# Performance work log

Measured on AMD Instinct MI355X. Metric: run time of the kernel, lower is better.

## Reference

```python
import jax, jax.numpy as jnp
from jax import lax

D_MODEL = 1024
BATCH = 4
SEQ = 4096
DEPTH = 1
DEC_BATCH = 128
DEC_SEQ = 8
PAST_LEN = 16384

LRU_WIDTH = D_MODEL
LRU_BLOCKS = 16
LRU_BLOCK = LRU_WIDTH // LRU_BLOCKS
CONV_WIDTH = 4
LRU_C = 8.0
N_HEADS = 16
N_KV_HEADS = 4
HEAD_DIM = 64
GROUP = N_HEADS // N_KV_HEADS
Q_WIDTH = N_HEADS * HEAD_DIM
KV_WIDTH = N_KV_HEADS * HEAD_DIM
WINDOW = 128
ATTN_BLOCK = 128
PEER_HEADS = 8
N_KEYS = 128
N_EXPERTS = N_KEYS * N_KEYS
KEY_DIM = 128
PEER_TOPK = 16
N_ACTIVE = PEER_HEADS * PEER_TOPK
PEER_CHUNK = 128
IN_SPLITS = (LRU_WIDTH, LRU_WIDTH, Q_WIDTH, KV_WIDTH, KV_WIDTH, D_MODEL, D_MODEL)
IN_COLS = LRU_WIDTH * 2 + Q_WIDTH + KV_WIDTH * 2 + D_MODEL * 2
EPS = 1e-6
NEG_INF = -1e30


def _rmsnorm(x, g):
    xf = x.astype(jnp.float32)
    y = xf * lax.rsqrt(jnp.mean(xf * xf, axis=-1, keepdims=True) + EPS)
    return (y * g.astype(jnp.float32)).astype(x.dtype)


def _split_in(z):
    parts, start = [], 0
    for w in IN_SPLITS:
        parts.append(z[..., start:start + w])
        start += w
    return parts


def _alibi_slopes():
    return 2.0 ** (-8.0 * jnp.arange(1, N_HEADS + 1, dtype=jnp.float32) / N_HEADS)


def _causal_conv(xr, buf, w, b):
    T = xr.shape[1]
    full = jnp.concatenate([buf.astype(xr.dtype), xr], axis=1)
    y = sum(full[:, j:j + T] * w[j] for j in range(CONV_WIDTH)) + b
    return y, full[:, -(CONV_WIDTH - 1):]


def _lin_combine(left, right):
    a1, b1 = left
    a2, b2 = right
    return a1 * a2, a2 * b1 + b2


def _rglru(xc, h0, w_a, b_a, w_x, b_x, lam):
    B, T, C = xc.shape
    xb = xc.reshape(B, T, LRU_BLOCKS, LRU_BLOCK)
    r = jax.nn.sigmoid((jnp.einsum('btnj,njk->btnk', xb, w_a).reshape(B, T, C) + b_a).astype(jnp.float32))
    i = jax.nn.sigmoid((jnp.einsum('btnj,njk->btnk', xb, w_x).reshape(B, T, C) + b_x).astype(jnp.float32))
    log_a = LRU_C * r * jax.nn.log_sigmoid(lam.astype(jnp.float32))
    a = jnp.exp(log_a)
    bterm = jnp.sqrt(-jnp.expm1(2.0 * log_a)) * (i * xc.astype(jnp.float32))
    bterm = bterm.at[:, 0].add(a[:, 0] * h0.astype(jnp.float32))
    _, h = lax.associative_scan(_lin_combine, (a, bterm), axis=1)
    return h, h[:, -1]


def _window_attend(q, k, v, qpos, kpos, sinks):
    B, L, Tq = q.shape[:3]
    s = jnp.einsum('blqkgd,blskd->blkgqs', q, k).astype(jnp.float32) * (HEAD_DIM ** -0.5)
    dist = qpos[:, :, None] - kpos[:, None, :]
    valid = (dist >= 0) & (dist <= WINDOW) & (kpos[:, None, :] >= 0)
    slopes = _alibi_slopes().reshape(N_KV_HEADS, GROUP)
    s = s - slopes[None, None, :, :, None, None] * dist.astype(jnp.float32)[None, :, None, None]
    s = jnp.where(valid[None, :, None, None], s, NEG_INF)
    sink = jnp.broadcast_to(sinks.astype(jnp.float32).reshape(1, 1, N_KV_HEADS, GROUP, 1, 1), s.shape[:-1] + (1,))
    p = jax.nn.softmax(jnp.concatenate([s, sink], axis=-1), axis=-1)[..., :-1]
    o = jnp.einsum('blkgqs,blskd->blqkgd', p.astype(v.dtype), v)
    return o.reshape(B, L * Tq, Q_WIDTH)


def _band(t):
    B, S = t.shape[:2]
    tb = t.reshape(B, S // ATTN_BLOCK, ATTN_BLOCK, N_KV_HEADS, HEAD_DIM)
    prev = jnp.concatenate([jnp.zeros_like(tb[:, :1]), tb[:, :-1]], axis=1)
    return jnp.concatenate([prev, tb], axis=2)


def _peer(xn, w_query, sub_keys, expert_u, expert_v):
    B, T, D = xn.shape
    n = B * T
    xt = xn.reshape(n, D)
    qr = (xt @ w_query).reshape(n, PEER_HEADS, 2, KEY_DIM)
    s = jnp.einsum('nhpd,hpkd->nhpk', qr, sub_keys).astype(jnp.float32)
    s_top, i_top = lax.top_k(s, PEER_TOPK)
    cand = (s_top[:, :, 0, :, None] + s_top[:, :, 1, None, :]).reshape(n, PEER_HEADS, PEER_TOPK * PEER_TOPK)
    cand_idx = (i_top[:, :, 0, :, None] * N_KEYS + i_top[:, :, 1, None, :]).reshape(n, PEER_HEADS, PEER_TOPK * PEER_TOPK)
    best, pos = lax.top_k(cand, PEER_TOPK)
    idx = jnp.take_along_axis(cand_idx, pos, axis=-1).reshape(n, N_ACTIVE)
    g = jax.nn.softmax(best, axis=-1).reshape(n, N_ACTIVE).astype(xt.dtype)
    pad = (-n) % PEER_CHUNK
    xt_p = jnp.pad(xt, ((0, pad), (0, 0))).reshape(-1, PEER_CHUNK, D)
    idx_p = jnp.pad(idx, ((0, pad), (0, 0))).reshape(-1, PEER_CHUNK, N_ACTIVE)
    g_p = jnp.pad(g, ((0, pad), (0, 0))).reshape(-1, PEER_CHUNK, N_ACTIVE)

    def expert_block(args):
        xc, ic, gc = args
        act = jax.nn.gelu(jnp.einsum('cd,ced->ce', xc, expert_u[ic])) * gc
        return jnp.einsum('ce,ced->cd', act, expert_v[ic])

    out = lax.map(expert_block, (xt_p, idx_p, g_p)).reshape(-1, D)[:n]
    return out.reshape(B, T, D)


def _layer(x, conv_buf, h0, k_past, v_past, norm1_g, w_in, conv_w, conv_b, rg_w_a, rg_b_a, rg_w_x, rg_b_x,
           rg_lambda, q_norm_g, k_norm_g, attn_sinks, w_branch_lru, w_branch_attn, w_out, norm2_g,
           peer_w_query, peer_sub_keys, expert_u, expert_v):
    B, T, _ = x.shape
    xn = _rmsnorm(x, norm1_g)
    xr, gr, q, k, v, ga, gb = _split_in(xn @ w_in)
    xc, new_conv = _causal_conv(xr, conv_buf, conv_w, conv_b)
    h, h_last = _rglru(xc, h0, rg_w_a, rg_b_a, rg_w_x, rg_b_x, rg_lambda)
    lru_out = h.astype(x.dtype) * jax.nn.gelu(gr)
    q = _rmsnorm(q.reshape(B, T, N_KV_HEADS, GROUP, HEAD_DIM), q_norm_g)
    k = _rmsnorm(k.reshape(B, T, N_KV_HEADS, HEAD_DIM), k_norm_g)
    v = v.reshape(B, T, N_KV_HEADS, HEAD_DIM)
    if k_past is None:
        nb = T // ATTN_BLOCK
        start = jnp.arange(nb)[:, None] * ATTN_BLOCK
        qpos = start + jnp.arange(ATTN_BLOCK)[None]
        kpos = start - ATTN_BLOCK + jnp.arange(2 * ATTN_BLOCK)[None]
        qb = q.reshape(B, nb, ATTN_BLOCK, N_KV_HEADS, GROUP, HEAD_DIM)
        attn = _window_attend(qb, _band(k), _band(v), qpos, kpos, attn_sinks)
        new_k, new_v = k[:, -WINDOW:], v[:, -WINDOW:]
    else:
        kk = jnp.concatenate([k_past.astype(k.dtype), k], axis=1)
        vv = jnp.concatenate([v_past.astype(v.dtype), v], axis=1)
        qpos = (PAST_LEN + jnp.arange(T))[None]
        kpos = (PAST_LEN - WINDOW + jnp.arange(WINDOW + T))[None]
        attn = _window_attend(q[:, None], kk[:, None], vv[:, None], qpos, kpos, attn_sinks)
        new_k, new_v = kk[:, -WINDOW:], vv[:, -WINDOW:]
    merged = jax.nn.sigmoid(ga) * (lru_out @ w_branch_lru) + jax.nn.sigmoid(gb) * (attn @ w_branch_attn)
    hres = x + merged @ w_out
    y = hres + _peer(_rmsnorm(hres, norm2_g), peer_w_query, peer_sub_keys, expert_u, expert_v)
    return y, new_conv, h_last, new_k, new_v


def setup_inputs(seed: int = 0) -> dict:
    key = jax.random.key(seed)
    ks = jax.random.split(key, 32)
    f32 = jnp.float32
    nrm = lambda k, shape, scale: jax.random.normal(k, shape, f32) * scale
    u = jax.random.uniform(ks[14], (DEPTH, LRU_WIDTH), f32, minval=0.9, maxval=0.999)
    sg = u ** (1.0 / LRU_C)
    lam = jnp.log(sg) - jnp.log1p(-sg)
    return {
        'x_prompt': nrm(ks[0], (BATCH, SEQ, D_MODEL), 1.0),
        'x_sample': nrm(ks[1], (DEC_BATCH, DEC_SEQ, D_MODEL), 1.0),
        'cache_conv': nrm(ks[2], (DEPTH, DEC_BATCH, CONV_WIDTH - 1, LRU_WIDTH), 1.0),
        'state_lru': nrm(ks[3], (DEPTH, DEC_BATCH, LRU_WIDTH), 0.5),
        'cache_k': nrm(ks[4], (DEPTH, DEC_BATCH, WINDOW, N_KV_HEADS, HEAD_DIM), 1.0),
        'cache_v': nrm(ks[5], (DEPTH, DEC_BATCH, WINDOW, N_KV_HEADS, HEAD_DIM), 1.0),
        'norm1_g': 1.0 + nrm(ks[6], (DEPTH, D_MODEL), 0.02),
        'w_in': nrm(ks[7], (DEPTH, D_MODEL, IN_COLS), D_MODEL ** -0.5),
        'conv_w': nrm(ks[8], (DEPTH, CONV_WIDTH, LRU_WIDTH), CONV_WIDTH ** -0.5),
        'conv_b': nrm(ks[9], (DEPTH, LRU_WIDTH), 0.01),
        'rg_w_a': nrm(ks[10], (DEPTH, LRU_BLOCKS, LRU_BLOCK, LRU_BLOCK), LRU_BLOCK ** -0.5),
        'rg_b_a': nrm(ks[11], (DEPTH, LRU_WIDTH), 0.01),
        'rg_w_x': nrm(ks[12], (DEPTH, LRU_BLOCKS, LRU_BLOCK, LRU_BLOCK), LRU_BLOCK ** -0.5),
        'rg_b_x': nrm(ks[13], (DEPTH, LRU_WIDTH), 0.01),
        'rg_lambda': lam,
        'q_norm_g': 1.0 + nrm(ks[15], (DEPTH, HEAD_DIM), 0.02),
        'k_norm_g': 1.0 + nrm(ks[16], (DEPTH, HEAD_DIM), 0.02),
        'attn_sinks': nrm(ks[17], (DEPTH, N_HEADS), 0.5),
        'w_branch_lru': nrm(ks[18], (DEPTH, LRU_WIDTH, D_MODEL), LRU_WIDTH ** -0.5),
        'w_branch_attn': nrm(ks[19], (DEPTH, Q_WIDTH, D_MODEL), Q_WIDTH ** -0.5),
        'w_out': nrm(ks[20], (DEPTH, D_MODEL, D_MODEL), D_MODEL ** -0.5),
        'norm2_g': 1.0 + nrm(ks[21], (DEPTH, D_MODEL), 0.02),
        'peer_w_query': nrm(ks[22], (DEPTH, D_MODEL, PEER_HEADS * 2 * KEY_DIM), D_MODEL ** -0.5),
        'peer_sub_keys': nrm(ks[23], (DEPTH, PEER_HEADS, 2, N_KEYS, KEY_DIM), KEY_DIM ** -0.5),
        'expert_u': nrm(ks[24], (DEPTH, N_EXPERTS, D_MODEL), D_MODEL ** -0.5),
        'expert_v': nrm(ks[25], (DEPTH, N_EXPERTS, D_MODEL), 0.1),
    }


def reference(x_prompt, x_sample, cache_conv, state_lru, cache_k, cache_v, norm1_g, w_in, conv_w, conv_b,
              rg_w_a, rg_b_a, rg_w_x, rg_b_x, rg_lambda, q_norm_g, k_norm_g, attn_sinks, w_branch_lru,
              w_branch_attn, w_out, norm2_g, peer_w_query, peer_sub_keys, expert_u, expert_v):
    yp, ys = x_prompt, x_sample
    conv_p, lru_p, k_p, v_p = [], [], [], []
    conv_s, lru_s, k_s, v_s = [], [], [], []
    for l in range(DEPTH):
        lp = (norm1_g[l], w_in[l], conv_w[l], conv_b[l], rg_w_a[l], rg_b_a[l], rg_w_x[l], rg_b_x[l],
              rg_lambda[l], q_norm_g[l], k_norm_g[l], attn_sinks[l], w_branch_lru[l], w_branch_attn[l],
              w_out[l], norm2_g[l], peer_w_query[l], peer_sub_keys[l], expert_u[l], expert_v[l])
        zero_buf = jnp.zeros((yp.shape[0], CONV_WIDTH - 1, LRU_WIDTH), yp.dtype)
        zero_h = jnp.zeros((yp.shape[0], LRU_WIDTH), jnp.float32)
        yp, c, h, kw, vw = _layer(yp, zero_buf, zero_h, None, None, *lp)
        conv_p.append(c); lru_p.append(h); k_p.append(kw); v_p.append(vw)
        ys, c, h, kw, vw = _layer(ys, cache_conv[l], state_lru[l], cache_k[l], cache_v[l], *lp)
        conv_s.append(c); lru_s.append(h); k_s.append(kw); v_s.append(vw)
    new_conv_p, new_lru_p = jnp.stack(conv_p), jnp.stack(lru_p)
    new_k_p, new_v_p = jnp.stack(k_p), jnp.stack(v_p)
    new_conv_s, new_lru_s = jnp.stack(conv_s), jnp.stack(lru_s)
    new_k_s, new_v_s = jnp.stack(k_s), jnp.stack(v_s)
    return (yp, ys, new_conv_p, new_lru_p, new_k_p, new_v_p, new_conv_s, new_lru_s, new_k_s, new_v_s)
```

## Files before the change

kernel.hip:

```cpp
#include <hip/hip_runtime.h>
#include <hip/hip_cooperative_groups.h>
#include <stdint.h>
#include <cstdio>
namespace cg = cooperative_groups;

typedef unsigned short u16;
typedef __attribute__((ext_vector_type(8))) short bf16x8;
typedef __attribute__((ext_vector_type(4))) float f32x4;

constexpr int D = 1024;
constexpr int NP = 16384;
constexpr int NTOK = 17408;
constexpr int SEQ = 4096;
constexpr int MT = 136;
constexpr float EPS = 1e-6f;

constexpr size_t O_Y = 0;
constexpr size_t O_CONVP = 17825792;
constexpr size_t O_LRUP = O_CONVP + 12288;
constexpr size_t O_KP = O_LRUP + 4096;
constexpr size_t O_VP = O_KP + 131072;
constexpr size_t O_CONVS = O_VP + 131072;
constexpr size_t O_LRUS = O_CONVS + 393216;
constexpr size_t O_KS = O_LRUS + 131072;
constexpr size_t O_VS = O_KS + 4194304;

constexpr size_t W_WTIN = 0;
constexpr size_t W_WTLRU = W_WTIN + (size_t)5632 * 1024 * 2;
constexpr size_t W_WTATTN = W_WTLRU + (size_t)1024 * 1024 * 2;
constexpr size_t W_WTOUT = W_WTATTN + (size_t)1024 * 1024 * 2;
constexpr size_t W_WTQ = W_WTOUT + (size_t)1024 * 1024 * 2;
constexpr size_t W_SK = W_WTQ + (size_t)2048 * 1024 * 2;
constexpr size_t W_RGA = W_SK + (size_t)16 * 128 * 128 * 2;
constexpr size_t W_RGX = W_RGA + (size_t)65536 * 2;
constexpr size_t W_EU = W_RGX + (size_t)65536 * 2;
constexpr size_t W_EV = W_EU + (size_t)16384 * 1024;
constexpr size_t W_ESC = W_EV + (size_t)16384 * 1024;
constexpr size_t W_XN = W_ESC + (size_t)32768 * 4;
constexpr size_t W_ZA = W_XN + (size_t)NTOK * 1024 * 2;
constexpr size_t W_ZB = W_ZA + (size_t)NTOK * 2048 * 2;
constexpr size_t W_AGG = W_ZB + (size_t)NTOK * 1536 * 2;
constexpr size_t W_SSQ = W_AGG + (size_t)128 * 1024 * 2 * 4;
constexpr size_t W_BAR = W_SSQ + (size_t)NTOK * 8 * 4;
constexpr size_t W_Q = W_BAR + (size_t)3456 * 4;
constexpr size_t W_ACT = W_Q + (size_t)8 * 256;
constexpr size_t W_END = W_ACT + (size_t)NTOK * 128 * 4;

constexpr int SMEM_BYTES = 81920;

struct Params {
  const float *x_prompt, *x_sample, *cache_conv, *state_lru, *cache_k, *cache_v, *norm1_g, *w_in, *conv_w,
      *conv_b, *rg_w_a, *rg_b_a, *rg_w_x, *rg_b_x, *rg_lambda, *q_norm_g, *k_norm_g, *attn_sinks,
      *w_branch_lru, *w_branch_attn, *w_out, *norm2_g, *peer_w_query, *peer_sub_keys, *expert_u, *expert_v;
  float* out;
  char* ws;
};

typedef const __attribute__((address_space(4))) Params KParams;
__device__ __forceinline__ KParams* fresh_params() {
  unsigned long long k = (unsigned long long)__builtin_amdgcn_kernarg_segment_ptr();
  asm volatile("" : "+s"(k));
  return (KParams*)k;
}
__device__ __forceinline__ u16 f2bf(float f) {
  uint32_t u = __float_as_uint(f);
  u += 0x7FFFu + ((u >> 16) & 1u);
  return (u16)(u >> 16);
}
__device__ __forceinline__ float bf2f(u16 h) { return __uint_as_float(((uint32_t)h) << 16); }
__device__ __forceinline__ uint32_t pack2(float a, float b) {
  uint32_t r;
  asm("v_cvt_pk_bf16_f32 %0, %1, %2" : "=v"(r) : "v"(a), "v"(b));
  return r;
}
__device__ __forceinline__ uint4 pack8(const float* v) {
  uint4 o;
  o.x = pack2(v[0], v[1]); o.y = pack2(v[2], v[3]); o.z = pack2(v[4], v[5]); o.w = pack2(v[6], v[7]);
  return o;
}
__device__ __forceinline__ void unpack8(uint4 u, float* v) {
  v[0] = __uint_as_float(u.x << 16); v[1] = __uint_as_float(u.x & 0xFFFF0000u);
  v[2] = __uint_as_float(u.y << 16); v[3] = __uint_as_float(u.y & 0xFFFF0000u);
  v[4] = __uint_as_float(u.z << 16); v[5] = __uint_as_float(u.z & 0xFFFF0000u);
  v[6] = __uint_as_float(u.w << 16); v[7] = __uint_as_float(u.w & 0xFFFF0000u);
}
__device__ __forceinline__ float sigmoidf_(float x) { return __builtin_amdgcn_rcpf(1.f + __expf(-x)); }
__device__ __forceinline__ float gelu_tanh(float x) {
  float y = 0.7978845608028654f * (x + 0.044715f * x * x * x);
  float t = 1.f - 2.f * __builtin_amdgcn_rcpf(__expf(2.f * y) + 1.f);
  return 0.5f * x * (1.f + t);
}
__device__ __forceinline__ uint32_t ordf(float f) {
  uint32_t u = __float_as_uint(f);
  return (u & 0x80000000u) ? ~u : (u | 0x80000000u);
}
__device__ __forceinline__ float unordf(uint32_t o) {
// ... 137 lines not shown
      }
    }
  }
  {
    u16* RA = (u16*)(ws + W_RGA);
    u16* RX = (u16*)(ws + W_RGX);
    for (size_t e = gtid; e < 65536; e += gsz) {
      int n = (int)(e >> 12), k = (int)((e >> 6) & 63), j = (int)(e & 63);
      RA[e] = f2bf(p.rg_w_a[n * 4096 + j * 64 + k]);
      RX[e] = f2bf(p.rg_w_x[n * 4096 + j * 64 + k]);
    }
  }
  plain_cvt(p.peer_sub_keys, (u16*)(ws + W_SK), (size_t)16 * 128 * 128, gtid, gsz);
  {
    const int lane = tid & 63;
    const int gw = (int)(gtid >> 6), nw = (int)(gsz >> 6);
    unsigned char* E8 = (unsigned char*)(ws + W_EU);
    float* ESC = (float*)(ws + W_ESC);
    for (int r = gw; r < 32768; r += nw) {
      const float* src = (r < 16384 ? p.expert_u : p.expert_v) + (size_t)(r & 16383) * 1024 + lane * 16;
      const float4 a0 = *(const float4*)src, a1 = *(const float4*)(src + 4), a2 = *(const float4*)(src + 8),
                   a3 = *(const float4*)(src + 12);
      float am = fmaxf(fmaxf(fmaxf(fabsf(a0.x), fabsf(a0.y)), fmaxf(fabsf(a0.z), fabsf(a0.w))),
                       fmaxf(fmaxf(fabsf(a1.x), fabsf(a1.y)), fmaxf(fabsf(a1.z), fabsf(a1.w))));
      am = fmaxf(am, fmaxf(fmaxf(fmaxf(fabsf(a2.x), fabsf(a2.y)), fmaxf(fabsf(a2.z), fabsf(a2.w))),
                           fmaxf(fmaxf(fabsf(a3.x), fabsf(a3.y)), fmaxf(fabsf(a3.z), fabsf(a3.w)))));
#pragma unroll
      for (int o = 32; o > 0; o >>= 1) am = fmaxf(am, __shfl_xor(am, o));
      const float sc = am > 0.f ? 224.f / am : 1.f;
      uint4 o4;
      int wv;
      wv = __builtin_amdgcn_cvt_pk_fp8_f32(a0.x * sc, a0.y * sc, 0, false);
      wv = __builtin_amdgcn_cvt_pk_fp8_f32(a0.z * sc, a0.w * sc, wv, true);
      o4.x = (uint32_t)wv;
      wv = __builtin_amdgcn_cvt_pk_fp8_f32(a1.x * sc, a1.y * sc, 0, false);
      wv = __builtin_amdgcn_cvt_pk_fp8_f32(a1.z * sc, a1.w * sc, wv, true);
      o4.y = (uint32_t)wv;
      wv = __builtin_amdgcn_cvt_pk_fp8_f32(a2.x * sc, a2.y * sc, 0, false);
      wv = __builtin_amdgcn_cvt_pk_fp8_f32(a2.z * sc, a2.w * sc, wv, true);
      o4.z = (uint32_t)wv;
      wv = __builtin_amdgcn_cvt_pk_fp8_f32(a3.x * sc, a3.y * sc, 0, false);
      wv = __builtin_amdgcn_cvt_pk_fp8_f32(a3.z * sc, a3.w * sc, wv, true);
      o4.w = (uint32_t)wv;
      if (r < 16384) *(uint4*)(E8 + (size_t)r * 1024 + lane * 16) = o4;
      else *(uint4*)(E8 + (size_t)16384 * 1024 + (size_t)(lane >> 3) * (16384 * 128) + (size_t)(r - 16384) * 128 + (lane & 7) * 16) = o4;
      if (lane == 0) ESC[r] = am > 0.f ? am * (1.f / 224.f) : 1.f;
    }
  }
}

constexpr int LDT = 72;
constexpr int CS_LD = 132;

__device__ __forceinline__ void gemm_tile(const u16* __restrict__ A, int lda, const u16* __restrict__ Bt, int ldb,
                                          int K, f32x4 (&acc)[4][4], char* smem, int tid) {
  const int lane = tid & 63, w = tid >> 6;
  const int wm = w >> 1, wn = w & 1;
  const int l15 = lane & 15, quad = lane >> 4;
  const int lr = w * 8 + (lane >> 3);
  const int lc = ((lane & 7) ^ ((lane >> 3) & 7)) * 8;
  const char* Ab = (const char*)A;
  const char* Bb = (const char*)Bt;
  const uint32_t ao = (uint32_t)(lr * lda + lc) * 2u, bo = (uint32_t)(lr * ldb + lc) * 2u;
  const uint32_t sa2 = 64u * (uint32_t)lda, sb2 = 64u * (uint32_t)ldb;
  const uint32_t kmask = (uint32_t)K - 1u, kst = (((uint32_t)blockIdx.x >> 3) * 64u) & kmask;
  char* lw = smem + w * 1024 + lane * 16;
  const int swz = l15 & 7;
  const char* Ar = smem + (wm * 64 + l15) * 128 + ((quad ^ swz) * 16);
  const char* Br = smem + 16384 + (wn * 64 + l15) * 128 + ((quad ^ swz) * 16);
  const char* Ar1 = smem + (wm * 64 + l15) * 128 + (((4 + quad) ^ swz) * 16);
  const char* Br1 = smem + 16384 + (wn * 64 + l15) * 128 + (((4 + quad) ^ swz) * 16);
#define GT_ISSUE(st, off)                                                                                   \
  {                                                                                                         \
    const uint32_t _o = (((uint32_t)(off) + kst) & kmask) * 2u;                                             \
    char* _l = lw + (st) * 32768;                                                                           \
    _Pragma("unroll") for (int j = 0; j < 4; j++) {                                                         \
      __builtin_amdgcn_global_load_lds((const unsigned*)(Ab + (size_t)(ao + j * sa2 + _o)), (unsigned*)(_l + j * 4096), 16, 0, 0);          \
      __builtin_amdgcn_global_load_lds((const unsigned*)(Bb + (size_t)(bo + j * sb2 + _o)), (unsigned*)(_l + 16384 + j * 4096), 16, 0, 0);  \
    }                                                                                                       \
  }
#define GT_MMA(st)                                                                                          \
  {                                                                                                         \
    const char* _ar = Ar + (st) * 32768; const char* _br = Br + (st) * 32768;                               \
    const char* _ar1 = Ar1 + (st) * 32768; const char* _br1 = Br1 + (st) * 32768;                           \
    bf16x8 a0[4], b0[4], a1[4], b1[4];                                                                      \
    _Pragma("unroll") for (int i = 0; i < 4; i++) {                                                         \
      a0[i] = *(const bf16x8*)(_ar + i * 2048);                                                             \
      b0[i] = *(const bf16x8*)(_br + i * 2048);                                                             \
    }                                                                                                       \
    _Pragma("unroll") for (int i = 0; i < 4; i++) {                                                         \
      a1[i] = *(const bf16x8*)(_ar1 + i * 2048);                                                            \
      b1[i] = *(const bf16x8*)(_br1 + i * 2048);                                                            \
    }                                                                                                       \
    __builtin_amdgcn_s_setprio(1);                                                                          \
    _Pragma("unroll") for (int i = 0; i < 4; i++)                                                           \
      _Pragma("unroll") for (int j = 0; j < 4; j++)                                                         \
        acc[i][j] = __builtin_amdgcn_mfma_f32_16x16x32_bf16(a0[i], b0[j], acc[i][j], 0, 0, 0);              \
    _Pragma("unroll") for (int i = 0; i < 4; i++)                                                           \
      _Pragma("unroll") for (int j = 0; j < 4; j++)                                                         \
        acc[i][j] = __builtin_amdgcn_mfma_f32_16x16x32_bf16(a1[i], b1[j], acc[i][j], 0, 0, 0);              \
    __builtin_amdgcn_s_setprio(0);                                                                          \
  }
  __syncthreads();
  GT_ISSUE(0, 0);
  for (int k0 = 0; k0 < K; k0 += 128) {
    asm volatile("s_waitcnt vmcnt(0) lgkmcnt(0)" ::: "memory");
    __builtin_amdgcn_s_barrier();
    asm volatile("" ::: "memory");
    GT_ISSUE(1, k0 + 64);
    GT_MMA(0);
    asm volatile("s_waitcnt vmcnt(0) lgkmcnt(0)" ::: "memory");
    __builtin_amdgcn_s_barrier();
    asm volatile("" ::: "memory");
    if (k0 + 128 < K) GT_ISSUE(0, k0 + 128);
    GT_MMA(1);
  }
#undef GT_ISSUE
#undef GT_MMA
}

__device__ __forceinline__ void tile_map(int it, int total, int NT, int& mt, int& nt, int vb) {
  const int G = gridDim.x;
  int T = it;
  {
    const int round = it / G;
    if (round * G + G <= total) T = round * G + vb;
  }
  const int g = T / (8 * NT), r = T - g * (8 * NT);
  nt = r >> 3;
  mt = g * 8 + (r & 7);
}

__device__ __forceinline__ void zero_acc(f32x4 (&acc)[4][4]) {
#pragma unroll
  for (int i = 0; i < 4; i++)
#pragma unroll
    for (int j = 0; j < 4; j++) acc[i][j] = (f32x4){0.f, 0.f, 0.f, 0.f};
}

__device__ __forceinline__ void acc_to_cs(const f32x4 (&acc)[4][4], float* Cs, int tid) {
  const int lane = tid & 63, w = tid >> 6;
  const int wm = w >> 1, wn = w & 1;
  const int l15 = lane & 15, quad = lane >> 4;
#pragma unroll
  for (int i = 0; i < 4; i++)
#pragma unroll
    for (int j = 0; j < 4; j++)
#pragma unroll
      for (int e = 0; e < 4; e++)
        Cs[(wm * 64 + i * 16 + quad * 4 + e) * CS_LD + wn * 64 + j * 16 + l15] = acc[i][j][e];
}

__device__ __forceinline__ void phase_g1(KParams& p, char* smem, int vb) {
  const int tid = opaque_tid();
  u16* As = (u16*)smem;
  u16* Bs = As + 2 * 128 * LDT;
  float* Cs = (float*)smem;
  const u16* XN = (const u16*)(p.ws + W_XN);
  const u16* WT = (const u16*)(p.ws + W_WTIN);
  for (int t = blockIdx.x; t < MT * 44; t += gridDim.x) {
    int mt, nt;
    tile_map(t, MT * 44, 44, mt, nt, vb);
    f32x4 acc[4][4];
    zero_acc(acc);
    gemm_tile(XN + (size_t)mt * 128 * 1024, 1024, WT + (size_t)nt * 128 * 1024, 1024, 1024, acc, smem, tid);
    __syncthreads();
    acc_to_cs(acc, Cs, tid);
    __syncthreads();
    const int n0 = nt * 128;
    u16* dst;
    int ldd, col;
    if (n0 < 2048) { dst = (u16*)(p.ws + W_ZA); ldd = 2048; col = n0; }
    else if (n0 < 3584) { dst = (u16*)(p.ws + W_ZB); ldd = 1536; col = n0 - 2048; }
    else { dst = (u16*)p.out; ldd = 2048; col = n0 - 3584; }
    const int cc = (tid & 15) * 8;
#pragma unroll
    for (int i = 0; i < 8; i++) {
      const int r = (tid >> 4) + 16 * i;
      float4 a = *(const float4*)(Cs + r * CS_LD + cc), b = *(const float4*)(Cs + r * CS_LD + cc + 4);
      float v[8] = {a.x, a.y, a.z, a.w, b.x, b.y, b.z, b.w};
      *(uint4*)(dst + (size_t)(mt * 128 + r) * ldd + col + cc) = pack8(v);
    }
    __syncthreads();
  }
}

constexpr int KS_LD = 72, VT_LD = 200, PS_LD = 168;
__device__ __forceinline__ void attn_item(KParams& p, char* smem, int item) {
  const int tid = opaque_tid(), lane = tid & 63, w = tid >> 6, l15 = lane & 15, quad = lane >> 4;
  u16* Ks = (u16*)smem;
  u16* Vt = Ks + 192 * KS_LD;
  u16* Ps = Vt + 64 * VT_LD + w * 16 * PS_LD;
  const u16* ZB = (const u16*)(p.ws + W_ZB);
  u16* ATT = (u16*)(p.ws + W_XN);
  const bool sample = item >= 1024;
  int b, qb = 0, kv, rowbase, p0 = 0;
  if (!sample) {
    kv = item & 3; qb = (item >> 2) & 63; b = item >> 8;
    p0 = qb * 64;
    rowbase = b * SEQ + p0;
  } else {
    int it = item - 1024;
    kv = it & 3; b = it >> 2;
    rowbase = NP + b * 8;
  }
  __syncthreads();
  {
    const int ch = tid & 7;
    float kg[8];
#pragma unroll
    for (int i = 0; i < 8; i++) kg[i] = p.k_norm_g[ch * 8 + i];
    const int nrows = sample ? 160 : 192;
    for (int c = tid; c < nrows * 8; c += 256) {
      const int row = c >> 3;
      float kf[8], vf[8];
      bool valid, donorm;
      if (!sample) {
        const int pos = p0 - 128 + row;
// ... 334 lines not shown
        }
        AGGP[mt * 1024 + c] = Pt;
        AGGH[mt * 1024 + c] = ht;
      }
    } else {
      float hin = 0.f;
#pragma unroll
      for (int q = 0; q < 4; q++) hin = carL[(q * 64 + lane) * 2] * hin + carL[(q * 64 + lane) * 2 + 1];
      for (int q = 0; q < w; q++) hin = aggL[(q * 64 + lane) * 2] * hin + aggL[(q * 64 + lane) * 2 + 1];
      float hh = hin;
#pragma unroll 8
      for (int rr = 0; rr < 32; rr++) {
        const int row = w * 32 + rr;
        const float av = aL[row * XC_LD + lane], bv = xcF[row * XC_LD + lane];
        hh = av * hh + bv;
        xcF[row * XC_LD + lane] = hh;
      }
      if (chunk == 31 && w == 3) p.out[O_LRUP + (size_t)(mt >> 5) * 1024 + c] = hh;
    }
  } else {
    float hh = 0.f;
    float h0v[4];
#pragma unroll
    for (int k = 0; k < 4; k++) h0v[k] = p.state_lru[(size_t)(((m0 - NP + w * 32) >> 3) + k) * 1024 + c];
#pragma unroll
    for (int rr = 0; rr < 32; rr++) {
      const int row = w * 32 + rr;
      const int bb = (m0 - NP + row) >> 3;
      const int t = row & 7;
      if (t == 0) hh = h0v[rr >> 3];
      const float av = aL[row * XC_LD + lane], bv = xcF[row * XC_LD + lane];
      hh = av * hh + bv;
      xcF[row * XC_LD + lane] = hh;
      if (t == 7) p.out[O_LRUS + (size_t)bb * 1024 + c] = hh;
    }
  }
  if (mode == 1) {
    __syncthreads();
    u16* LO = (u16*)(p.ws + W_ZB);
    const int ch = tid & 7;
#pragma unroll
    for (int it = 0; it < 4; it++) {
      const int r = (tid >> 3) + it * 32;
      float g[8];
      unpack8(*(const uint4*)(ZA + (size_t)(m0 + r) * 2048 + 1024 + cb + ch * 8), g);
      const float4 h0 = *(const float4*)(xcF + r * XC_LD + ch * 8), h1 = *(const float4*)(xcF + r * XC_LD + ch * 8 + 4);
      float v[8] = {h0.x * gelu_tanh(g[0]), h0.y * gelu_tanh(g[1]), h0.z * gelu_tanh(g[2]), h0.w * gelu_tanh(g[3]),
                    h1.x * gelu_tanh(g[4]), h1.y * gelu_tanh(g[5]), h1.z * gelu_tanh(g[6]), h1.w * gelu_tanh(g[7])};
      *(uint4*)(LO + (size_t)(m0 + r) * 1024 + cb + ch * 8) = pack8(v);
    }
  }
}

__device__ __forceinline__ void phase_g3(KParams& p, char* smem, int vb) {
  const int tid = opaque_tid();
  u16* As = (u16*)smem;
  u16* Bs = As + 2 * 128 * LDT;
  float* Cs = (float*)smem;
  const u16* LO = (const u16*)(p.ws + W_ZB);
  const u16* ATT = (const u16*)(p.ws + W_XN);
  const u16* WL = (const u16*)(p.ws + W_WTLRU);
  const u16* WA = (const u16*)(p.ws + W_WTATTN);
  const u16* ZC = (const u16*)p.out;
  u16* MG = (u16*)(p.ws + W_ZA);
  for (int t = blockIdx.x; t < MT * 8; t += gridDim.x) {
    int mt, nt;
    tile_map(t, MT * 8, 8, mt, nt, vb);
    const int cc = (tid & 15) * 8;
#pragma unroll
    for (int pass = 0; pass < 2; pass++) {
      f32x4 acc[4][4];
      zero_acc(acc);
      gemm_tile((pass ? ATT : LO) + (size_t)mt * 128 * 1024, 1024, (pass ? WA : WL) + (size_t)nt * 128 * 1024, 1024, 1024,
                acc, smem, tid);
      __syncthreads();
      acc_to_cs(acc, Cs, tid);
      __syncthreads();
#pragma unroll
      for (int i = 0; i < 8; i++) {
        const int r = (tid >> 4) + 16 * i;
        const size_t row = (size_t)(mt * 128 + r);
        float4 a = *(const float4*)(Cs + r * CS_LD + cc), b = *(const float4*)(Cs + r * CS_LD + cc + 4);
        float v[8] = {a.x, a.y, a.z, a.w, b.x, b.y, b.z, b.w};
        float g[8];
        unpack8(*(const uint4*)(ZC + row * 2048 + pass * 1024 + nt * 128 + cc), g);
        u16* mp = MG + row * 1024 + nt * 128 + cc;
        if (pass == 0) {
#pragma unroll
          for (int q = 0; q < 8; q++) v[q] *= sigmoidf_(g[q]);
        } else {
          float pv[8];
          unpack8(*(const uint4*)mp, pv);
#pragma unroll
          for (int q = 0; q < 8; q++) v[q] = pv[q] + v[q] * sigmoidf_(g[q]);
        }
        *(uint4*)mp = pack8(v);
      }
      __syncthreads();
    }
  }
}

__device__ __forceinline__ void phase_g4(KParams& p, char* smem, int vb) {
  const int tid = opaque_tid();
  u16* As = (u16*)smem;
  u16* Bs = As + 2 * 128 * LDT;
  float* Cs = (float*)smem;
  const u16* MG = (const u16*)(p.ws + W_ZA);
  const u16* WO = (const u16*)(p.ws + W_WTOUT);
  u16* HG = (u16*)(p.ws + W_ZB);
  float* SSQ = (float*)(p.ws + W_SSQ);
  for (int t = blockIdx.x; t < MT * 8; t += gridDim.x) {
    int mt, nt;
    tile_map(t, MT * 8, 8, mt, nt, vb);
    f32x4 acc[4][4];
    zero_acc(acc);
    gemm_tile(MG + (size_t)mt * 128 * 1024, 1024, WO + (size_t)nt * 128 * 1024, 1024, 1024, acc, smem, tid);
    __syncthreads();
    acc_to_cs(acc, Cs, tid);
    __syncthreads();
    const int cc = (tid & 15) * 8;
    const float4 g0 = *(const float4*)(p.norm2_g + nt * 128 + cc), g1 = *(const float4*)(p.norm2_g + nt * 128 + cc + 4);
#pragma unroll
    for (int i = 0; i < 8; i++) {
      const int r = (tid >> 4) + 16 * i;
      const int row = mt * 128 + r;
      float4 a = *(const float4*)(Cs + r * CS_LD + cc), b = *(const float4*)(Cs + r * CS_LD + cc + 4);
      const float* xr = xrow(p, row) + nt * 128 + cc;
      float4 x0 = *(const float4*)xr, x1 = *(const float4*)(xr + 4);
      a.x += x0.x; a.y += x0.y; a.z += x0.z; a.w += x0.w;
      b.x += x1.x; b.y += x1.y; b.z += x1.z; b.w += x1.w;
      float* ho = p.out + O_Y + (size_t)row * 1024 + nt * 128 + cc;
      *(float4*)ho = a;
      *(float4*)(ho + 4) = b;
      float v[8] = {a.x * g0.x, a.y * g0.y, a.z * g0.z, a.w * g0.w, b.x * g1.x, b.y * g1.y, b.z * g1.z, b.w * g1.w};
      *(uint4*)(HG + (size_t)row * 1024 + nt * 128 + cc) = pack8(v);
      float ss = a.x * a.x + a.y * a.y + a.z * a.z + a.w * a.w + b.x * b.x + b.y * b.y + b.z * b.z + b.w * b.w;
      ss += __shfl_xor(ss, 1);
      ss += __shfl_xor(ss, 2);
      ss += __shfl_xor(ss, 4);
      ss += __shfl_xor(ss, 8);
      if ((tid & 15) == 0) SSQ[(size_t)row * 8 + nt] = ss;
    }
    __syncthreads();
  }
}

__device__ __forceinline__ float row_rstd(const float* SSQ, int row) {
  const float4 a = *(const float4*)(SSQ + (size_t)row * 8), b = *(const float4*)(SSQ + (size_t)row * 8 + 4);
  const float ss = ((a.x + a.y) + (a.z + a.w)) + ((b.x + b.y) + (b.z + b.w));
  return rsqrtf(ss * (1.f / 1024.f) + EPS);
}

__device__ __forceinline__ void phase_g5(KParams& p, char* smem, int vb) {
  const int tid = opaque_tid();
  u16* As = (u16*)smem;
  u16* Bs = As + 2 * 128 * LDT;
  float* Cs = (float*)smem;
  const u16* HG = (const u16*)(p.ws + W_ZB);
  const u16* WQ = (const u16*)(p.ws + W_WTQ);
  const float* SSQ = (const float*)(p.ws + W_SSQ);
  u16* QR = (u16*)(p.ws + W_ZA);
  for (int t = blockIdx.x; t < MT * 16; t += gridDim.x) {
    int mt, nt;
    tile_map(t, MT * 16, 16, mt, nt, vb);
    f32x4 acc[4][4];
    zero_acc(acc);
    gemm_tile(HG + (size_t)mt * 128 * 1024, 1024, WQ + (size_t)nt * 128 * 1024, 1024, 1024, acc, smem, tid);
    __syncthreads();
    acc_to_cs(acc, Cs, tid);
    __syncthreads();
    const int cc = (tid & 15) * 8;
#pragma unroll
    for (int i = 0; i < 8; i++) {
      const int r = (tid >> 4) + 16 * i;
      const int row = mt * 128 + r;
      const float rs = row_rstd(SSQ, row);
      float4 a = *(const float4*)(Cs + r * CS_LD + cc), b = *(const float4*)(Cs + r * CS_LD + cc + 4);
      float v[8] = {a.x * rs, a.y * rs, a.z * rs, a.w * rs, b.x * rs, b.y * rs, b.z * rs, b.w * rs};
      *(uint4*)(QR + (size_t)row * 2048 + nt * 128 + cc) = pack8(v);
    }
    __syncthreads();
  }
}

__device__ __forceinline__ void phase_g6(KParams& p, char* smem, int vb) {
  const int tid = opaque_tid();
  u16* As = (u16*)smem;
  u16* Bs = As + 2 * 128 * LDT;
  float* Cs = (float*)smem;
  uint32_t* Cu = (uint32_t*)smem;
  uint32_t* TK0 = (uint32_t*)(smem + 128 * CS_LD * 4);
  const u16* QR = (const u16*)(p.ws + W_ZA);
  const u16* SK = (const u16*)(p.ws + W_SK);
  int* IDX = (int*)(p.ws + W_XN);
  float* GW = (float*)(p.ws + W_XN + (size_t)NTOK * 128 * 4);
  const int row = tid >> 1, half = tid & 1;
  for (int t = blockIdx.x; t < MT * 8; t += gridDim.x) {
    int mt, h;
    tile_map(t, MT * 8, 8, mt, h, vb);
    uint32_t tk[16];
    for (int pp = 0; pp < 2; pp++) {
      f32x4 acc[4][4];
      zero_acc(acc);
      gemm_tile(QR + (size_t)mt * 128 * 2048 + h * 256 + pp * 128, 2048, SK + (size_t)(h * 2 + pp) * 16384, 128, 128, acc,
                smem, tid);
      __syncthreads();
      acc_to_cs(acc, Cs, tid);
      __syncthreads();
#pragma unroll
      for (int g = 0; g < 4; g++) {
        uint32_t sg[16];
#pragma unroll
        for (int q4 = 0; q4 < 4; q4++) {
          const int col = half * 64 + g * 16 + q4 * 4;
          const float4 v = *(const float4*)(Cs + row * CS_LD + col);
          sg[q4 * 4 + 0] = (ordf(v.x) & ~0x7Fu) | (uint32_t)(127 - col);
          sg[q4 * 4 + 1] = (ordf(v.y) & ~0x7Fu) | (uint32_t)(126 - col);
          sg[q4 * 4 + 2] = (ordf(v.z) & ~0x7Fu) | (uint32_t)(125 - col);
          sg[q4 * 4 + 3] = (ordf(v.w) & ~0x7Fu) | (uint32_t)(124 - col);
        }
        sort16_desc(sg);
        if (g == 0) {
#pragma unroll
          for (int q = 0; q < 16; q++) tk[q] = sg[q];
        } else {
          merge16_desc(tk, sg);
        }
      }
      __syncthreads();
      if (half == 1) {
#pragma unroll
        for (int q = 0; q < 16; q++) Cu[row * 16 + q] = tk[q];
      }
      __syncthreads();
      if (half == 0) {
        {
          uint32_t sg[16];
#pragma unroll
          for (int q4 = 0; q4 < 4; q4++) {
            const uint4 u = *(const uint4*)(Cu + row * 16 + q4 * 4);
            sg[q4 * 4] = u.x; sg[q4 * 4 + 1] = u.y; sg[q4 * 4 + 2] = u.z; sg[q4 * 4 + 3] = u.w;
          }
          merge16_desc(tk, sg);
        }
        if (pp == 0) {
#pragma unroll
          for (int q = 0; q < 16; q++) TK0[row * 16 + q] = tk[q];
        } else {
#pragma unroll
          for (int q = 0; q < 16; q++) Cu[2048 + row * 16 + q] = tk[q];
        }
      }
      __syncthreads();
    }
    if (half == 0) {
      float va[16], vb[16];
#pragma unroll
// ... 344 lines not shown
```

Before: 1.373 ms.

## Split tail GEMM tiles into half-width tiles to balance the last wave

Makes gemm_tile generic over the N tile width, so 128x64 tiles are possible alongside 128x128. In the G3, G4 and G5 phases the first tiles run at full width and the remaining tail tiles are each split into two half-width tiles, so more blocks share the final partial wave. The per-row sum-of-squares buffer is widened to 16 partials per row to handle 64-column tiles. Half-width tiles reuse the A operand less and pay the epilogue and sync overhead more times.

```diff
diff --git a/kernel.hip b/kernel.hip
--- a/kernel.hip
+++ b/kernel.hip
@@ -41,7 +41,7 @@
 constexpr size_t W_ZB = W_ZA + (size_t)NTOK * 2048 * 2;
 constexpr size_t W_AGG = W_ZB + (size_t)NTOK * 1536 * 2;
 constexpr size_t W_SSQ = W_AGG + (size_t)128 * 1024 * 2 * 4;
-constexpr size_t W_BAR = W_SSQ + (size_t)NTOK * 8 * 4;
+constexpr size_t W_BAR = W_SSQ + (size_t)NTOK * 16 * 4;
 constexpr size_t W_Q = W_BAR + (size_t)3456 * 4;
 constexpr size_t W_ACT = W_Q + (size_t)8 * 256;
 constexpr size_t W_END = W_ACT + (size_t)NTOK * 128 * 4;
@@ -285,8 +285,10 @@
 constexpr int LDT = 72;
 constexpr int CS_LD = 132;
 
+template <int NW>
 __device__ __forceinline__ void gemm_tile(const u16* __restrict__ A, int lda, const u16* __restrict__ Bt, int ldb,
-                                          int K, f32x4 (&acc)[4][4], char* smem, int tid) {
+                                          int K, f32x4 (&acc)[4][NW / 32], char* smem, int tid) {
+  constexpr int NJ = NW / 32;
   const int lane = tid & 63, w = tid >> 6;
   const int wm = w >> 1, wn = w & 1;
   const int l15 = lane & 15, quad = lane >> 4;
@@ -300,37 +302,37 @@
   char* lw = smem + w * 1024 + lane * 16;
   const int swz = l15 & 7;
   const char* Ar = smem + (wm * 64 + l15) * 128 + ((quad ^ swz) * 16);
-  const char* Br = smem + 16384 + (wn * 64 + l15) * 128 + ((quad ^ swz) * 16);
+  const char* Br = smem + 16384 + (wn * (NW / 2) + l15) * 128 + ((quad ^ swz) * 16);
   const char* Ar1 = smem + (wm * 64 + l15) * 128 + (((4 + quad) ^ swz) * 16);
-  const char* Br1 = smem + 16384 + (wn * 64 + l15) * 128 + (((4 + quad) ^ swz) * 16);
+  const char* Br1 = smem + 16384 + (wn * (NW / 2) + l15) * 128 + (((4 + quad) ^ swz) * 16);
 #define GT_ISSUE(st, off)                                                                                   \
   {                                                                                                         \
     const uint32_t _o = (((uint32_t)(off) + kst) & kmask) * 2u;                                             \
     char* _l = lw + (st) * 32768;                                                                           \
     _Pragma("unroll") for (int j = 0; j < 4; j++) {                                                         \
       __builtin_amdgcn_global_load_lds((const unsigned*)(Ab + (size_t)(ao + j * sa2 + _o)), (unsigned*)(_l + j * 4096), 16, 0, 0);          \
-      __builtin_amdgcn_global_load_lds((const unsigned*)(Bb + (size_t)(bo + j * sb2 + _o)), (unsigned*)(_l + 16384 + j * 4096), 16, 0, 0);  \
+      if (j < NJ) __builtin_amdgcn_global_load_lds((const unsigned*)(Bb + (size_t)(bo + j * sb2 + _o)), (unsigned*)(_l + 16384 + j * 4096), 16, 0, 0);  \
     }                                                                                                       \
   }
 #define GT_MMA(st)                                                                                          \
   {                                                                                                         \
     const char* _ar = Ar + (st) * 32768; const char* _br = Br + (st) * 32768;                               \
     const char* _ar1 = Ar1 + (st) * 32768; const char* _br1 = Br1 + (st) * 32768;                           \
-    bf16x8 a0[4], b0[4], a1[4], b1[4];                                                                      \
+    bf16x8 a0[4], b0[NJ], a1[4], b1[NJ];                                                                      \
     _Pragma("unroll") for (int i = 0; i < 4; i++) {                                                         \
       a0[i] = *(const bf16x8*)(_ar + i * 2048);                                                             \
-      b0[i] = *(const bf16x8*)(_br + i * 2048);                                                             \
+      if (i < NJ) b0[i] = *(const bf16x8*)(_br + i * 2048);                                                 \
     }                                                                                                       \
     _Pragma("unroll") for (int i = 0; i < 4; i++) {                                                         \
       a1[i] = *(const bf16x8*)(_ar1 + i * 2048);                                                            \
-      b1[i] = *(const bf16x8*)(_br1 + i * 2048);                                                            \
+      if (i < NJ) b1[i] = *(const bf16x8*)(_br1 + i * 2048);                                                \
     }                                                                                                       \
     __builtin_amdgcn_s_setprio(1);                                                                          \
     _Pragma("unroll") for (int i = 0; i < 4; i++)                                                           \
-      _Pragma("unroll") for (int j = 0; j < 4; j++)                                                         \
+      _Pragma("unroll") for (int j = 0; j < NJ; j++)                                                        \
         acc[i][j] = __builtin_amdgcn_mfma_f32_16x16x32_bf16(a0[i], b0[j], acc[i][j], 0, 0, 0);              \
     _Pragma("unroll") for (int i = 0; i < 4; i++)                                                           \
-      _Pragma("unroll") for (int j = 0; j < 4; j++)                                                         \
+      _Pragma("unroll") for (int j = 0; j < NJ; j++)                                                        \
         acc[i][j] = __builtin_amdgcn_mfma_f32_16x16x32_bf16(a1[i], b1[j], acc[i][j], 0, 0, 0);              \
     __builtin_amdgcn_s_setprio(0);                                                                          \
   }
@@ -364,24 +366,26 @@
   mt = g * 8 + (r & 7);
 }
 
-__device__ __forceinline__ void zero_acc(f32x4 (&acc)[4][4]) {
+template <int NJ>
+__device__ __forceinline__ void zero_acc(f32x4 (&acc)[4][NJ]) {
 #pragma unroll
   for (int i = 0; i < 4; i++)
 #pragma unroll
-    for (int j = 0; j < 4; j++) acc[i][j] = (f32x4){0.f, 0.f, 0.f, 0.f};
-}
-
-__device__ __forceinline__ void acc_to_cs(const f32x4 (&acc)[4][4], float* Cs, int tid) {
+    for (int j = 0; j < NJ; j++) acc[i][j] = (f32x4){0.f, 0.f, 0.f, 0.f};
+}
+
+template <int NJ>
+__device__ __forceinline__ void acc_to_cs(const f32x4 (&acc)[4][NJ], float* Cs, int tid) {
   const int lane = tid & 63, w = tid >> 6;
   const int wm = w >> 1, wn = w & 1;
   const int l15 = lane & 15, quad = lane >> 4;
 #pragma unroll
   for (int i = 0; i < 4; i++)
 #pragma unroll
-    for (int j = 0; j < 4; j++)
+    for (int j = 0; j < NJ; j++)
 #pragma unroll
       for (int e = 0; e < 4; e++)
-        Cs[(wm * 64 + i * 16 + quad * 4 + e) * CS_LD + wn * 64 + j * 16 + l15] = acc[i][j][e];
+        Cs[(wm * 64 + i * 16 + quad * 4 + e) * CS_LD + wn * (NJ * 16) + j * 16 + l15] = acc[i][j][e];
 }
 
 __device__ __forceinline__ void phase_g1(KParams& p, char* smem, int vb) {
@@ -396,7 +400,7 @@
     tile_map(t, MT * 44, 44, mt, nt, vb);
     f32x4 acc[4][4];
     zero_acc(acc);
-    gemm_tile(XN + (size_t)mt * 128 * 1024, 1024, WT + (size_t)nt * 128 * 1024, 1024, 1024, acc, smem, tid);
+    gemm_tile<128>(XN + (size_t)mt * 128 * 1024, 1024, WT + (size_t)nt * 128 * 1024, 1024, 1024, acc, smem, tid);
     __syncthreads();
     acc_to_cs(acc, Cs, tid);
     __syncthreads();
@@ -837,10 +841,9 @@
   }
 }
 
-__device__ __forceinline__ void phase_g3(KParams& p, char* smem, int vb) {
+template <int NW>
+__device__ __forceinline__ void g3_tile(KParams& p, char* smem, int mt, int n0) {
   const int tid = opaque_tid();
-  u16* As = (u16*)smem;
-  u16* Bs = As + 2 * 128 * LDT;
   float* Cs = (float*)smem;
   const u16* LO = (const u16*)(p.ws + W_ZB);
   const u16* ATT = (const u16*)(p.ws + W_XN);
@@ -848,124 +851,156 @@
   const u16* WA = (const u16*)(p.ws + W_WTATTN);
   const u16* ZC = (const u16*)p.out;
   u16* MG = (u16*)(p.ws + W_ZA);
-  for (int t = blockIdx.x; t < MT * 8; t += gridDim.x) {
+  constexpr int TPR = NW / 8;
+  constexpr int RPI = 256 / TPR;
+  const int cc = (tid % TPR) * 8;
+#pragma unroll
+  for (int pass = 0; pass < 2; pass++) {
+    f32x4 acc[4][NW / 32];
+    zero_acc(acc);
+    gemm_tile<NW>((pass ? ATT : LO) + (size_t)mt * 128 * 1024, 1024, (pass ? WA : WL) + (size_t)n0 * 1024, 1024, 1024, acc,
+                  smem, tid);
+    __syncthreads();
+    acc_to_cs(acc, Cs, tid);
+    __syncthreads();
+#pragma unroll
+    for (int i = 0; i < 128 / RPI; i++) {
+      const int r = (tid / TPR) + RPI * i;
+      const size_t row = (size_t)(mt * 128 + r);
+      float4 a = *(const float4*)(Cs + r * CS_LD + cc), b = *(const float4*)(Cs + r * CS_LD + cc + 4);
+      float v[8] = {a.x, a.y, a.z, a.w, b.x, b.y, b.z, b.w};
+      float g[8];
+      unpack8(*(const uint4*)(ZC + row * 2048 + pass * 1024 + n0 + cc), g);
+      u16* mp = MG + row * 1024 + n0 + cc;
+      if (pass == 0) {
+#pragma unroll
+        for (int q = 0; q < 8; q++) v[q] *= sigmoidf_(g[q]);
+      } else {
+        float pv[8];
+        unpack8(*(const uint4*)mp, pv);
+#pragma unroll
+        for (int q = 0; q < 8; q++) v[q] = pv[q] + v[q] * sigmoidf_(g[q]);
+      }
+      *(uint4*)mp = pack8(v);
+    }
+    __syncthreads();
+  }
+}
+
+__device__ __forceinline__ void phase_g3(KParams& p, char* smem, int vb) {
+  for (int it = blockIdx.x; it < 1024 + 128; it += gridDim.x) {
     int mt, nt;
-    tile_map(t, MT * 8, 8, mt, nt, vb);
-    const int cc = (tid & 15) * 8;
-#pragma unroll
-    for (int pass = 0; pass < 2; pass++) {
-      f32x4 acc[4][4];
-      zero_acc(acc);
-      gemm_tile((pass ? ATT : LO) + (size_t)mt * 128 * 1024, 1024, (pass ? WA : WL) + (size_t)nt * 128 * 1024, 1024, 1024,
-                acc, smem, tid);
-      __syncthreads();
-      acc_to_cs(acc, Cs, tid);
-      __syncthreads();
-#pragma unroll
-      for (int i = 0; i < 8; i++) {
-        const int r = (tid >> 4) + 16 * i;
-        const size_t row = (size_t)(mt * 128 + r);
-        float4 a = *(const float4*)(Cs + r * CS_LD + cc), b = *(const float4*)(Cs + r * CS_LD + cc + 4);
-        float v[8] = {a.x, a.y, a.z, a.w, b.x, b.y, b.z, b.w};
-        float g[8];
-        unpack8(*(const uint4*)(ZC + row * 2048 + pass * 1024 + nt * 128 + cc), g);
-        u16* mp = MG + row * 1024 + nt * 128 + cc;
-        if (pass == 0) {
-#pragma unroll
-          for (int q = 0; q < 8; q++) v[q] *= sigmoidf_(g[q]);
-        } else {
-          float pv[8];
-          unpack8(*(const uint4*)mp, pv);
-#pragma unroll
-          for (int q = 0; q < 8; q++) v[q] = pv[q] + v[q] * sigmoidf_(g[q]);
-        }
-        *(uint4*)mp = pack8(v);
-      }
-      __syncthreads();
-    }
-  }
-}
-
-__device__ __forceinline__ void phase_g4(KParams& p, char* smem, int vb) {
+    if (it < 1024) {
+      tile_map(it, MT * 8, 8, mt, nt, vb);
+      g3_tile<128>(p, smem, mt, nt * 128);
+    } else {
+      tile_map(1024 + ((it - 1024) >> 1), MT * 8, 8, mt, nt, vb);
+      g3_tile<64>(p, smem, mt, nt * 128 + ((it - 1024) & 1) * 64);
+    }
+  }
+}
+
+template <int NW>
+__device__ __forceinline__ void g4_tile(KParams& p, char* smem, int mt, int n0) {
   const int tid = opaque_tid();
-  u16* As = (u16*)smem;
-  u16* Bs = As + 2 * 128 * LDT;
   float* Cs = (float*)smem;
   const u16* MG = (const u16*)(p.ws + W_ZA);
   const u16* WO = (const u16*)(p.ws + W_WTOUT);
   u16* HG = (u16*)(p.ws + W_ZB);
   float* SSQ = (float*)(p.ws + W_SSQ);
-  for (int t = blockIdx.x; t < MT * 8; t += gridDim.x) {
+  constexpr int TPR = NW / 8;
+  constexpr int RPI = 256 / TPR;
+  f32x4 acc[4][NW / 32];
+  zero_acc(acc);
+  gemm_tile<NW>(MG + (size_t)mt * 128 * 1024, 1024, WO + (size_t)n0 * 1024, 1024, 1024, acc, smem, tid);
+  __syncthreads();
+  acc_to_cs(acc, Cs, tid);
+  __syncthreads();
+  const int cc = (tid % TPR) * 8;
+  const float4 g0 = *(const float4*)(p.norm2_g + n0 + cc), g1 = *(const float4*)(p.norm2_g + n0 + cc + 4);
+#pragma unroll
+  for (int i = 0; i < 128 / RPI; i++) {
+    const int r = (tid / TPR) + RPI * i;
+    const int row = mt * 128 + r;
+    float4 a = *(const float4*)(Cs + r * CS_LD + cc), b = *(const float4*)(Cs + r * CS_LD + cc + 4);
+    const float* xr = xrow(p, row) + n0 + cc;
+    float4 x0 = *(const float4*)xr, x1 = *(const float4*)(xr + 4);
+    a.x += x0.x; a.y += x0.y; a.z += x0.z; a.w += x0.w;
+    b.x += x1.x; b.y += x1.y; b.z += x1.z; b.w += x1.w;
+    float* ho = p.out + O_Y + (size_t)row * 1024 + n0 + cc;
+    *(float4*)ho = a;
+    *(float4*)(ho + 4) = b;
+    float v[8] = {a.x * g0.x, a.y * g0.y, a.z * g0.z, a.w * g0.w, b.x * g1.x, b.y * g1.y, b.z * g1.z, b.w * g1.w};
+    *(uint4*)(HG + (size_t)row * 1024 + n0 + cc) = pack8(v);
+    float ss = a.x * a.x + a.y * a.y + a.z * a.z + a.w * a.w + b.x * b.x + b.y * b.y + b.z * b.z + b.w * b.w;
+    ss += __shfl_xor(ss, 1);
+    ss += __shfl_xor(ss, 2);
+    ss += __shfl_xor(ss, 4);
+    if ((tid & 7) == 0) SSQ[(size_t)row * 16 + ((n0 + cc) >> 6)] = ss;
+  }
+  __syncthreads();
+}
+
+__device__ __forceinline__ void phase_g4(KParams& p, char* smem, int vb) {
+  for (int it = blockIdx.x; it < 1024 + 128; it += gridDim.x) {
     int mt, nt;
-    tile_map(t, MT * 8, 8, mt, nt, vb);
-    f32x4 acc[4][4];
-    zero_acc(acc);
-    gemm_tile(MG + (size_t)mt * 128 * 1024, 1024, WO + (size_t)nt * 128 * 1024, 1024, 1024, acc, smem, tid);
-    __syncthreads();
-    acc_to_cs(acc, Cs, tid);
-    __syncthreads();
-    const int cc = (tid & 15) * 8;
-    const float4 g0 = *(const float4*)(p.norm2_g + nt * 128 + cc), g1 = *(const float4*)(p.norm2_g + nt * 128 + cc + 4);
-#pragma unroll
-    for (int i = 0; i < 8; i++) {
-      const int r = (tid >> 4) + 16 * i;
-      const int row = mt * 128 + r;
-      float4 a = *(const float4*)(Cs + r * CS_LD + cc), b = *(const float4*)(Cs + r * CS_LD + cc + 4);
-      const float* xr = xrow(p, row) + nt * 128 + cc;
-      float4 x0 = *(const float4*)xr, x1 = *(const float4*)(xr + 4);
-      a.x += x0.x; a.y += x0.y; a.z += x0.z; a.w += x0.w;
-      b.x += x1.x; b.y += x1.y; b.z += x1.z; b.w += x1.w;
-      float* ho = p.out + O_Y + (size_t)row * 1024 + nt * 128 + cc;
-      *(float4*)ho = a;
-      *(float4*)(ho + 4) = b;
-      float v[8] = {a.x * g0.x, a.y * g0.y, a.z * g0.z, a.w * g0.w, b.x * g1.x, b.y * g1.y, b.z * g1.z, b.w * g1.w};
-      *(uint4*)(HG + (size_t)row * 1024 + nt * 128 + cc) = pack8(v);
-      float ss = a.x * a.x + a.y * a.y + a.z * a.z + a.w * a.w + b.x * b.x + b.y * b.y + b.z * b.z + b.w * b.w;
-      ss += __shfl_xor(ss, 1);
-      ss += __shfl_xor(ss, 2);
-      ss += __shfl_xor(ss, 4);
-      ss += __shfl_xor(ss, 8);
-      if ((tid & 15) == 0) SSQ[(size_t)row * 8 + nt] = ss;
-    }
-    __syncthreads();
+    if (it < 1024) {
+      tile_map(it, MT * 8, 8, mt, nt, vb);
+      g4_tile<128>(p, smem, mt, nt * 128);
+    } else {
+      tile_map(1024 + ((it - 1024) >> 1), MT * 8, 8, mt, nt, vb);
+      g4_tile<64>(p, smem, mt, nt * 128 + ((it - 1024) & 1) * 64);
+    }
   }
 }
 
 __device__ __forceinline__ float row_rstd(const float* SSQ, int row) {
-  const float4 a = *(const float4*)(SSQ + (size_t)row * 8), b = *(const float4*)(SSQ + (size_t)row * 8 + 4);
-  const float ss = ((a.x + a.y) + (a.z + a.w)) + ((b.x + b.y) + (b.z + b.w));
+  const float4 a = *(const float4*)(SSQ + (size_t)row * 16), b = *(const float4*)(SSQ + (size_t)row * 16 + 4),
+               c = *(const float4*)(SSQ + (size_t)row * 16 + 8), d = *(const float4*)(SSQ + (size_t)row * 16 + 12);
+  const float ss = (((a.x + a.y) + (a.z + a.w)) + ((b.x + b.y) + (b.z + b.w))) +
+                   (((c.x + c.y) + (c.z + c.w)) + ((d.x + d.y) + (d.z + d.w)));
   return rsqrtf(ss * (1.f / 1024.f) + EPS);
 }
 
-__device__ __forceinline__ void phase_g5(KParams& p, char* smem, int vb) {
+template <int NW>
+__device__ __forceinline__ void g5_tile(KParams& p, char* smem, int mt, int n0) {
   const int tid = opaque_tid();
-  u16* As = (u16*)smem;
-  u16* Bs = As + 2 * 128 * LDT;
   float* Cs = (float*)smem;
   const u16* HG = (const u16*)(p.ws + W_ZB);
   const u16* WQ = (const u16*)(p.ws + W_WTQ);
   const float* SSQ = (const float*)(p.ws + W_SSQ);
   u16* QR = (u16*)(p.ws + W_ZA);
-  for (int t = blockIdx.x; t < MT * 16; t += gridDim.x) {
+  constexpr int TPR = NW / 8;
+  constexpr int RPI = 256 / TPR;
+  f32x4 acc[4][NW / 32];
+  zero_acc(acc);
+  gemm_tile<NW>(HG + (size_t)mt * 128 * 1024, 1024, WQ + (size_t)n0 * 1024, 1024, 1024, acc, smem, tid);
+  __syncthreads();
+  acc_to_cs(acc, Cs, tid);
+  __syncthreads();
+  const int cc = (tid % TPR) * 8;
+#pragma unroll
+  for (int i = 0; i < 128 / RPI; i++) {
+    const int r = (tid / TPR) + RPI * i;
+    const int row = mt * 128 + r;
+    const float rs = row_rstd(SSQ, row);
+    float4 a = *(const float4*)(Cs + r * CS_LD + cc), b = *(const float4*)(Cs + r * CS_LD + cc + 4);
+    float v[8] = {a.x * rs, a.y * rs, a.z * rs, a.w * rs, b.x * rs, b.y * rs, b.z * rs, b.w * rs};
+    *(uint4*)(QR + (size_t)row * 2048 + n0 + cc) = pack8(v);
+  }
+  __syncthreads();
+}
+
+__device__ __forceinline__ void phase_g5(KParams& p, char* smem, int vb) {
+  for (int it = blockIdx.x; it < 2048 + 256; it += gridDim.x) {
     int mt, nt;
-    tile_map(t, MT * 16, 16, mt, nt, vb);
-    f32x4 acc[4][4];
-    zero_acc(acc);
-    gemm_tile(HG + (size_t)mt * 128 * 1024, 1024, WQ + (size_t)nt * 128 * 1024, 1024, 1024, acc, smem, tid);
-    __syncthreads();
-    acc_to_cs(acc, Cs, tid);
-    __syncthreads();
-    const int cc = (tid & 15) * 8;
-#pragma unroll
-    for (int i = 0; i < 8; i++) {
-      const int r = (tid >> 4) + 16 * i;
-      const int row = mt * 128 + r;
-      const float rs = row_rstd(SSQ, row);
-      float4 a = *(const float4*)(Cs + r * CS_LD + cc), b = *(const float4*)(Cs + r * CS_LD + cc + 4);
-      float v[8] = {a.x * rs, a.y * rs, a.z * rs, a.w * rs, b.x * rs, b.y * rs, b.z * rs, b.w * rs};
-      *(uint4*)(QR + (size_t)row * 2048 + nt * 128 + cc) = pack8(v);
-    }
-    __syncthreads();
+    if (it < 2048) {
+      tile_map(it, MT * 16, 16, mt, nt, vb);
+      g5_tile<128>(p, smem, mt, nt * 128);
+    } else {
+      tile_map(2048 + ((it - 2048) >> 1), MT * 16, 16, mt, nt, vb);
+      g5_tile<64>(p, smem, mt, nt * 128 + ((it - 2048) & 1) * 64);
+    }
   }
 }
 
@@ -988,7 +1023,7 @@
     for (int pp = 0; pp < 2; pp++) {
       f32x4 acc[4][4];
       zero_acc(acc);
-      gemm_tile(QR + (size_t)mt * 128 * 2048 + h * 256 + pp * 128, 2048, SK + (size_t)(h * 2 + pp) * 16384, 128, 128, acc,
+      gemm_tile<128>(QR + (size_t)mt * 128 * 2048 + h * 256 + pp * 128, 2048, SK + (size_t)(h * 2 + pp) * 16384, 128, 128, acc,
                 smem, tid);
       __syncthreads();
       acc_to_cs(acc, Cs, tid);
```

After: 1.363 ms. No clear change (-0.7%).
